# Optimization experiments

Hardware: AMD Instinct MI355X
Metric: run time of the kernel (lower is better)

The kernel has to match this reference:

```python
import jax, jax.numpy as jnp
from jax import lax
import numpy as np

D_MODEL = 1024
BATCH = 2
SEQ = 8192
DEPTH = 2
DEC_BATCH = 128
DEC_SEQ = 4
PAST_LEN = 8192
PAGE_SIZE = 128

N_EVEN = (DEPTH + 1) // 2
N_ODD = DEPTH // 2
N_MOD = 9
EPS = 1e-6
NEG = -1e30
GLA_HEADS = 4
GLA_DK = D_MODEL // 16
GLA_DV = D_MODEL // 8
GLA_GATE_RANK = 16
GLA_TAU = 16.0
GLA_CHUNK = 64
POOL_WINDOWS = (2, 4, 8, 16)
POOL_GROUP = D_MODEL // 8
POOL_WIDTH = len(POOL_WINDOWS) * POOL_GROUP
POOL_HIST = max(POOL_WINDOWS) - 1
MLA_HEADS = 8
MLA_Q_RANK = 3 * D_MODEL // 8
MLA_KV_RANK = D_MODEL // 4
MLA_NOPE = D_MODEL // 16
MLA_ROPE = D_MODEL // 32
MLA_V = D_MODEL // 16
MLA_SCALE = (MLA_NOPE + MLA_ROPE) ** -0.5
ROPE_BASE = 10000.0
Q_BLOCK = 128
CONV_WIDTH = 31
CONV_CH = D_MODEL // 2
CONV_HIST = CONV_WIDTH - 1
D_FF = 2816
EV_IN_SIZES = (GLA_HEADS * GLA_DK, GLA_HEADS * GLA_DK, GLA_HEADS * GLA_DV, GLA_HEADS * GLA_DV, GLA_GATE_RANK, POOL_WIDTH)
EV_IN = sum(EV_IN_SIZES)
EV_OUT = GLA_HEADS * GLA_DV + POOL_WIDTH
OD_IN_SIZES = (MLA_Q_RANK, MLA_KV_RANK, MLA_ROPE, 2 * CONV_CH)
OD_IN = sum(OD_IN_SIZES)
OD_OUT = MLA_HEADS * MLA_V + CONV_CH


def split_cols(z, sizes):
    idx = np.cumsum(sizes)[:-1].tolist()
    return jnp.split(z, idx, axis=-1)


def rmsnorm(x, g):
    xf = x.astype(jnp.float32)
    y = xf * lax.rsqrt(jnp.mean(xf * xf, axis=-1, keepdims=True) + EPS)
    return (y * g.astype(jnp.float32)).astype(x.dtype)


def layernorm(x, g, b):
    xf = x.astype(jnp.float32)
    mu = jnp.mean(xf, axis=-1, keepdims=True)
    var = jnp.mean(jnp.square(xf - mu), axis=-1, keepdims=True)
    y = (xf - mu) * lax.rsqrt(var + EPS)
    return (y * g.astype(jnp.float32) + b.astype(jnp.float32)).astype(x.dtype)


def rope(x, pos):
    half = x.shape[-1] // 2
    freqs = ROPE_BASE ** (-jnp.arange(half, dtype=jnp.float32) / half)
    ang = pos.astype(jnp.float32)[:, None] * freqs[None, :]
    shape = (pos.shape[0],) + (1,) * (x.ndim - 3) + (half,)
    cos = jnp.cos(ang).reshape(shape)
    sin = jnp.sin(ang).reshape(shape)
    xf = x.astype(jnp.float32)
    x1, x2 = xf[..., :half], xf[..., half:]
    return jnp.concatenate([x1 * cos - x2 * sin, x2 * cos + x1 * sin], axis=-1).astype(x.dtype)


def modulate(x, g, shift, scale):
    return rmsnorm(x, g) * (1.0 + scale[:, None, :]) + shift[:, None, :]


def swiglu(h, w1, w3, w2):
    return (jax.nn.silu(h @ w1) * (h @ w3)) @ w2


def gla_recurrence(q, k, v, log_a, s0):
    B, T, H, _ = q.shape
    DV = v.shape[-1]
    C = GLA_CHUNK if T % GLA_CHUNK == 0 else T
    n = T // C

    def chunks(t):
        return t.astype(jnp.float32).reshape(B, n, C, H, t.shape[-1]).transpose(1, 0, 3, 2, 4)

    causal = jnp.tril(jnp.ones((C, C), dtype=bool))

    def step(S, inp):
        qc, kc, vc, ac = inp
        b = jnp.cumsum(ac, axis=2)
        b_last = b[:, :, -1:, :]
        qi = qc * jnp.exp(b)
        ki = kc * jnp.exp(-b)
        att = jnp.where(causal, jnp.einsum('bhtk,bhsk->bhts', qi, ki), 0.0)
        o = jnp.einsum('bhtk,bhkv->bhtv', qi, S) + jnp.einsum('bhts,bhsv->bhtv', att, vc)
        S = jnp.exp(b_last)[:, :, 0, :, None] * S + jnp.einsum('bhsk,bhsv->bhkv', kc * jnp.exp(b_last - b), vc)
        return S, o

    S, o = lax.scan(step, s0.astype(jnp.float32), (chunks(q), chunks(k), chunks(v), chunks(log_a)))
    o = o.transpose(1, 0, 3, 2, 4).reshape(B, T, H, DV)
    return o.astype(v.dtype), S.astype(s0.dtype)


def pool_mix(u, hist, p0, pool_w, pool_scale):
    B, T, _ = u.shape
    L = POOL_HIST
    full = jnp.concatenate([hist, u], axis=1)
    cs = jnp.cumsum(full.astype(jnp.float32), axis=1)
    cs = jnp.concatenate([jnp.zeros((B, 1, POOL_WIDTH), jnp.float32), cs], axis=1)
    t = jnp.arange(T)
    means = []
    for g, w in enumerate(POOL_WINDOWS):
        sl = slice(g * POOL_GROUP, (g + 1) * POOL_GROUP)
        win = cs[:, L + 1:, sl] - cs[:, L + 1 - w:L + 1 - w + T, sl]
        cnt = jnp.minimum(p0 + t + 1, w).astype(jnp.float32)
        means.append(win / cnt[None, :, None])
    pooled = jnp.concatenate(means, axis=-1).astype(u.dtype) - u
    mixed = jnp.einsum('btgc,gcd->btgd', pooled.reshape(B, T, len(POOL_WINDOWS), POOL_GROUP), pool_w)
    return mixed.reshape(B, T, POOL_WIDTH) * pool_scale, full[:, -L:]


def even_mixer(h, s0, hist, p0, w_in, gate_w2, gate_b, out_norm, pool_w, pool_scale, w_out):
    B, T, _ = h.shape
    q, k, v, r, g_low, u = split_cols(h @ w_in, EV_IN_SIZES)
    log_a = jax.nn.log_sigmoid((g_low @ gate_w2 + gate_b).astype(jnp.float32)) / GLA_TAU
    hd = lambda t, d: t.reshape(B, T, GLA_HEADS, d)
    o, S = gla_recurrence(hd(q, GLA_DK) * (GLA_DK ** -0.5), hd(k, GLA_DK), hd(v, GLA_DV), hd(log_a, GLA_DK), s0)
    o = rmsnorm(o, out_norm.reshape(GLA_HEADS, GLA_DV)).reshape(B, T, GLA_HEADS * GLA_DV) * jax.nn.silu(r)
    pooled, hist_new = pool_mix(u, hist, p0, pool_w, pool_scale)
    y = jnp.concatenate([o, pooled], axis=-1) @ w_out
    return y, S, hist_new


def mla_scores(q_lat, q_rope, ckv, kr):
    s = jnp.einsum('bqhr,bkr->bhqk', q_lat, ckv, preferred_element_type=jnp.float32)
    s = s + jnp.einsum('bqhd,bkd->bhqk', q_rope, kr, preferred_element_type=jnp.float32)
    return s * MLA_SCALE


def mla_prompt(q_lat, q_rope, ckv, kr):
    B, T, H, R = q_lat.shape
    blk = Q_BLOCK if T % Q_BLOCK == 0 else T
    nb = T // blk
    kpos = jnp.arange(T)

    def one(args):
        ql, qr, qpos = args
        s = mla_scores(ql, qr, ckv, kr)
        s = jnp.where(kpos[None, :] <= qpos[:, None], s, NEG)
        p = jax.nn.softmax(s, axis=-1).astype(ckv.dtype)
        return jnp.einsum('bhqk,bkr->bqhr', p, ckv)

    to_blocks = lambda t: t.reshape((B, nb, blk) + t.shape[2:]).swapaxes(0, 1)
    out = lax.map(one, (to_blocks(q_lat), to_blocks(q_rope), kpos.reshape(nb, blk)))
    return out.swapaxes(0, 1).reshape(B, T, H, R)


def mla_sample(q_lat, q_rope, ckv, kr, past_ckv, past_kr):
    T = q_lat.shape[1]
    P = past_ckv.shape[1]
    s_past = mla_scores(q_lat, q_rope, past_ckv, past_kr)
    s_new = mla_scores(q_lat, q_rope, ckv, kr)
    s_new = jnp.where(jnp.tril(jnp.ones((T, T), dtype=bool)), s_new, NEG)
    p = jax.nn.softmax(jnp.concatenate([s_past, s_new], axis=-1), axis=-1).astype(ckv.dtype)
    return (jnp.einsum('bhqk,bkr->bqhr', p[..., :P], past_ckv)
            + jnp.einsum('bhqk,bkr->bqhr', p[..., P:], ckv))


def odd_mixer(h, conv_hist, p0, past, w_in, q_norm, w_uq, kv_norm, w_uk, w_uv,
              conv_w, conv_b, conv_norm_g, conv_norm_b, w_out):
    B, T, _ = h.shape
    cq, ckv_raw, kr_raw, glu = split_cols(h @ w_in, OD_IN_SIZES)
    pos = p0 + jnp.arange(T)
    q = (rmsnorm(cq, q_norm) @ w_uq).reshape(B, T, MLA_HEADS, MLA_NOPE + MLA_ROPE)
    q_nope, q_rope = q[..., :MLA_NOPE], rope(q[..., MLA_NOPE:], pos)
    q_lat = jnp.einsum('bthd,rhd->bthr', q_nope, w_uk)
    ckv = rmsnorm(ckv_raw, kv_norm)
    kr = rope(kr_raw, pos)
    if past is None:
        lat = mla_prompt(q_lat, q_rope, ckv, kr)
    else:
        lat = mla_sample(q_lat, q_rope, ckv, kr, past[0], past[1])
    attn = jnp.einsum('bthr,rhv->bthv', lat, w_uv).reshape(B, T, MLA_HEADS * MLA_V)
    a, gt = jnp.split(glu, 2, axis=-1)
    u = a * jax.nn.sigmoid(gt)
    full = jnp.concatenate([conv_hist, u], axis=1)
    cv = lax.conv_general_dilated(full, conv_w[:, None, :], window_strides=(1,), padding='VALID',
                                  dimension_numbers=('NWC', 'WIO', 'NWC'), feature_group_count=CONV_CH)
    cv = jax.nn.silu(layernorm(cv + conv_b, conv_norm_g, conv_norm_b))
    y = jnp.concatenate([attn, cv], axis=-1) @ w_out
    return y, ckv, kr, full[:, -CONV_HIST:]


def forward(x, c, p0, gla_init, pool_init, conv_init, mla_past, p):
    B = x.shape[0]
    new_gla, new_pool, new_ckv, new_kr, new_conv = [], [], [], [], []
    for layer in range(DEPTH):
        mod = (jax.nn.silu(c) @ p['ada_w'][layer] + p['ada_b'][layer]).reshape(B, N_MOD, D_MODEL)
        h = modulate(x, p['norm_g'][layer, 0], mod[:, 0], mod[:, 1])
        x = x + 0.5 * mod[:, 2][:, None, :] * swiglu(h, p['ffn_w1'][layer, 0], p['ffn_w3'][layer, 0], p['ffn_w2'][layer, 0])
        h = modulate(x, p['norm_g'][layer, 1], mod[:, 3], mod[:, 4])
        i = layer // 2
        if layer % 2 == 0:
            y, S, hist = even_mixer(h, gla_init[i], pool_init[i], p0, p['ev_w_in'][i], p['ev_gate_w2'][i], p['ev_gate_b'][i],
                                    p['ev_out_norm'][i], p['ev_pool_w'][i], p['ev_pool_scale'][i], p['ev_w_out'][i])
            new_gla.append(S)
            new_pool.append(hist)
        else:
            past = None if mla_past is None else mla_past[i]
            y, ckv, kr, chist = odd_mixer(h, conv_init[i], p0, past, p['od_w_in'][i], p['od_q_norm'][i], p['od_w_uq'][i],
                                          p['od_kv_norm'][i], p['od_w_uk'][i], p['od_w_uv'][i], p['od_conv_w'][i],
                                          p['od_conv_b'][i], p['od_conv_norm_g'][i], p['od_conv_norm_b'][i], p['od_w_out'][i])
            new_ckv.append(ckv)
            new_kr.append(kr)
            new_conv.append(chist)
        x = x + mod[:, 5][:, None, :] * y
        h = modulate(x, p['norm_g'][layer, 2], mod[:, 6], mod[:, 7])
        x = x + 0.5 * mod[:, 8][:, None, :] * swiglu(h, p['ffn_w1'][layer, 1], p['ffn_w3'][layer, 1], p['ffn_w2'][layer, 1])
    y = rmsnorm(x, p['final_norm'])
    return (y, jnp.stack(new_gla), jnp.stack(new_pool), jnp.stack(new_ckv), jnp.stack(new_kr), jnp.stack(new_conv))
# ... rest of the reference not shown
```

## Files before the change

kernel.hip:

```cpp
#include <hip/hip_runtime.h>
#include <cstdio>
#include <cstdint>
#define GAS __attribute__((address_space(1)))
#define LAS __attribute__((address_space(3)))
constexpr int DM = 1024, MP = 16384, MS = 512, MT = MP + MS, TP = 8192, NBAT = 130, FF = 2816;
constexpr int MODLD = 18432;
constexpr int ZE = 2304, ZO = 1792;
constexpr float QSCALE = 0.10206207261596577f * 1.4426950408889634f;
__device__ __forceinline__ int bidx(int row) { return row < MP ? (row >> 13) : 2 + ((row - MP) >> 2); }
__device__ __forceinline__ int posof(int row) { return row < MP ? (row & (TP - 1)) : TP + ((row - MP) & 3); }
__device__ __forceinline__ float bf2f(unsigned short b) { return __uint_as_float(((unsigned)b) << 16); }
__device__ __forceinline__ unsigned f2bf(float f) { unsigned u = __builtin_bit_cast(unsigned, f); return (u + 0x7fffu + ((u >> 16) & 1u)) >> 16; }
__device__ __forceinline__ unsigned pk2(float lo, float hi) { return f2bf(lo) | (f2bf(hi) << 16); }
__device__ __forceinline__ float sigmoidf_(float x) { return __builtin_amdgcn_rcpf(1.0f + __expf(-x)); }
__device__ __forceinline__ float siluf_(float x) { return x * __builtin_amdgcn_rcpf(1.0f + __expf(-x)); }
namespace pg8 {
#define PG8_LAS __attribute__((address_space(3)))
typedef unsigned short bf16_t;
typedef short bf16x8 __attribute__((ext_vector_type(8)));
typedef float f32x4 __attribute__((ext_vector_type(4)));
typedef unsigned u32x4 __attribute__((ext_vector_type(4)));
constexpr int BM = 256, BK = 64, HALF = 128, HTB = HALF * BK * 2  , STAGE_BYTES = 8 * HTB, NXCD = 8, WGM = 8;

__host__ __device__ __forceinline__ int lds_byte(int r, int c) { const int st = (r >> 4) * 2 + (c >> 5), rr = r & 15, cc = c & 31, ob = rr * 64 + cc * 2; return st * 1024 + (ob ^ (((ob >> 9) & 1) << 5)); }
// ... 180 lines not shown
    } else {
        PG8_STAGE(PG8_SB(0, 0), cB, voffB); PG8_STAGE(PG8_SA(0, 0), cA, voffA); PG8_STAGE(PG8_SB(0, 1), cB + hstepB, voffB); PG8_STAGE(PG8_SA(0, 1), cA + hstepA, voffA);
        if (wr == 1) PG8_BAR;
        PG8_WAIT_V(4); PG8_BAR;
        PG8_STAGE(PG8_SB(1, 0), cB + kstep, voffB); PG8_STAGE(PG8_SA(1, 0), cA + kstep, voffA); PG8_STAGE(PG8_SB(1, 1), cB + hstepB + kstep, voffB);
        PG8_WAIT_V(6); PG8_BAR;
    }
    for (;;) {
        const bool has_next = S.next(ui + 1, nxt);
        const char* nA = has_next ? (const char*)g.A + (size_t)nxt.pm * tstepA + (size_t)nxt.koff * 2 : cA; const char* nB = has_next ? (const char*)g.Bt + (size_t)nxt.pn * tstepB + (size_t)nxt.koff * 2 : cB;
        for (int t = 0; t < nt; t += 2) {
            const bool last = (t == nt - 2);
            const char* a1 = cA + (size_t)(t + 1) * kstep;
            const char* a2 = last ? nA : cA + (size_t)(t + 2) * kstep; const char* b2 = last ? nB : cB + (size_t)(t + 2) * kstep;
            const char* a3 = a2 + kstep; const char* b3 = b2 + kstep;
            if (last && has_next) S.a_ready(nxt);
            if constexpr (SP2) {
            PG8_LDB(B0, 0, 0); PG8_LDB(B1, 0, 1); PG8_SCHED; PG8_LDA(At, 0, 0); PG8_STAGE(PG8_SA(1, 1), a1 + hstepA, voffA);
            PG8_WAIT_V(8); PG8_WAIT_L(0); PG8_BAR; PG8_MMA(0, 0, At, B0); PG8_MMA(0, 1, At, B1); PG8_BAR; PG8_SCHED;
            PG8_LDA(At, 0, 1); PG8_STAGE(PG8_SB(0, 0), b2, voffB); PG8_STAGE(PG8_SB(0, 1), b2 + hstepB, voffB); PG8_STAGE(PG8_SA(0, 0), a2, voffA);
            PG8_WAIT_V(8); PG8_WAIT_L(0); PG8_BAR; PG8_MMA(1, 0, At, B0); PG8_MMA(1, 1, At, B1); PG8_BAR; PG8_SCHED;
            PG8_LDB(B0, 1, 0); PG8_LDB(B1, 1, 1); PG8_SCHED; PG8_LDA(At, 1, 0); PG8_STAGE(PG8_SA(0, 1), a2 + hstepA, voffA);
            PG8_WAIT_V(8); PG8_WAIT_L(0); PG8_BAR; PG8_MMA(0, 0, At, B0); PG8_MMA(0, 1, At, B1); PG8_BAR; PG8_SCHED;
            PG8_LDA(At, 1, 1); PG8_STAGE(PG8_SB(1, 0), b3, voffB); PG8_STAGE(PG8_SB(1, 1), b3 + hstepB, voffB); PG8_STAGE(PG8_SA(1, 0), a3, voffA);
            PG8_WAIT_V(8); PG8_WAIT_L(0); PG8_BAR; PG8_MMA(1, 0, At, B0); PG8_MMA(1, 1, At, B1); PG8_BAR; PG8_SCHED;
            } else {
            PG8_LDB(B0, 0, 0); PG8_SCHED; PG8_LDA(At, 0, 0); PG8_STAGE(PG8_SA(1, 1), a1 + hstepA, voffA);
            PG8_WAIT_L(8); PG8_BAR; PG8_WAIT_L(0); PG8_MMA(0, 0, At, B0); PG8_BAR; PG8_SCHED;
            PG8_LDB(B1, 0, 1); PG8_STAGE(PG8_SB(0, 0), b2, voffB);
            PG8_BAR; PG8_WAIT_L(0); PG8_MMA(0, 1, At, B1); PG8_BAR;
            PG8_LDA(At, 0, 1); PG8_STAGE(PG8_SA(0, 0), a2, voffA);
            PG8_BAR; PG8_WAIT_L(0); PG8_MMA(1, 0, At, B0); PG8_BAR; PG8_SCHED;
            PG8_STAGE(PG8_SB(0, 1), b2 + hstepB, voffB);
            PG8_WAIT_V(6); PG8_BAR; PG8_MMA(1, 1, At, B1); PG8_BAR;
            PG8_LDB(B0, 1, 0); PG8_SCHED; PG8_LDA(At, 1, 0); PG8_STAGE(PG8_SA(0, 1), a2 + hstepA, voffA);
            PG8_WAIT_L(8); PG8_BAR; PG8_WAIT_L(0); PG8_MMA(0, 0, At, B0); PG8_BAR; PG8_SCHED;
            PG8_LDB(B1, 1, 1); PG8_STAGE(PG8_SB(1, 0), b3, voffB);
            PG8_BAR; PG8_WAIT_L(0); PG8_MMA(0, 1, At, B1); PG8_BAR;
            PG8_LDA(At, 1, 1); PG8_STAGE(PG8_SA(1, 0), a3, voffA);
            PG8_BAR; PG8_WAIT_L(0); PG8_MMA(1, 0, At, B0); PG8_BAR; PG8_SCHED;
            PG8_STAGE(PG8_SB(1, 1), b3 + hstepB, voffB);
            PG8_WAIT_V(6); PG8_BAR; PG8_MMA(1, 1, At, B1); PG8_BAR;
            }
        }
        if constexpr (ALIGN_EPI) { if (wr == 0) PG8_BAR; }
        if constexpr (!Epi::AFTER_DRAIN) { E(acc, cur, wr, wc, fr, fq); S.done(cur); }
        if (!has_next) break;
#pragma unroll
        for (int a = 0; a < 2; ++a)
#pragma unroll
            for (int b = 0; b < 2; ++b)
#pragma unroll
                for (int m = 0; m < 4; ++m)
#pragma unroll
                    for (int n = 0; n < 2; ++n) acc[a][b][m][n] = (f32x4){0.f, 0.f, 0.f, 0.f};
        cur = nxt; cA = nA; cB = nB; ++ui;
        if constexpr (ALIGN_EPI) { if (wr == 1) PG8_BAR; }
    }
    PG8_WAIT_V(0);
    if constexpr (!ALIGN_EPI) { if (wr == 0) PG8_BAR; }
    PG8_BAR;
    if constexpr (Epi::AFTER_DRAIN) { E.fused(acc, cur, wr, wc, fr, fq, lds, wid, lane); S.done(cur); }
#undef PG8_SA
#undef PG8_SB
#undef PG8_STAGE
#undef PG8_LDA
#undef PG8_LDB
#undef PG8_MMA
#undef PG8_WAIT_V
#undef PG8_WAIT_L
#undef PG8_BAR
#undef PG8_SCHED
}
}
constexpr size_t MiB = 1u << 20;
constexpr size_t WS_CTL = 0, CTL_ZERO_BYTES = 1 * MiB;
constexpr size_t WS_W13T = 2 * MiB, W13T_STRIDE = 11 * MiB;
constexpr size_t WS_W2T = 46 * MiB, W2T_STRIDE = 5767168;
constexpr size_t WS_EVIN = 68 * MiB, WS_EVOUT = 73 * MiB, WS_ODIN = 75 * MiB, WS_ODOUT = 79 * MiB, WS_WUQ = 81 * MiB, WS_WKV = 82 * MiB;
constexpr size_t WS_ADAT = 83 * MiB, WS_SC = 119 * MiB, WS_RT = 120 * MiB, WS_MOD = 122 * MiB;
constexpr size_t WS_X = 140 * MiB, WS_H = 206 * MiB, WS_ACT = 239 * MiB, WS_Z = 330 * MiB, WS_OP = 405 * MiB;
constexpr size_t WS_US = 438 * MiB, WS_DS = 470 * MiB, WS_CQN = 471 * MiB, WS_CKVB = 484 * MiB, WS_KRB = 493 * MiB, WS_Q = 495 * MiB, WS_KV = 520 * MiB;
constexpr size_t WS_PART = 552 * MiB, WS_QD = 586 * MiB, WS_SLAB = 592 * MiB, WS_DUMMY = 616 * MiB, WS_BCS = 682 * MiB, WS_END = 698 * MiB;
constexpr int NSPLIT = 4, PART_F = 32 * 256 + 64;
constexpr size_t O_Y = 0, O_GLAP = 17301504, O_GLAS = O_GLAP + 65536, O_POOLP = O_GLAS + 4194304, O_POOLS = O_POOLP + 15360, O_CKV = O_POOLS + 983040,
                 O_KR = O_CKV + 4325376, O_CONVP = O_KR + 540672, O_CONVS = O_CONVP + 30720, O_END = O_CONVS + 1966080;
constexpr int CW_TMO = 0, CW_CODE = 1, CW_BAR = 4096;
constexpr int RING_BYTES = 131072, LDSCTL_OFF = RING_BYTES, MISC_OFF = LDSCTL_OFF + 320, LDS_BYTES = 147456;
constexpr int NWAVES = 8;

typedef unsigned short bf16;
typedef unsigned v4u __attribute__((ext_vector_type(4)));
typedef unsigned v2u __attribute__((ext_vector_type(2)));
typedef float f32x4 __attribute__((ext_vector_type(4)));
typedef float f32x2 __attribute__((ext_vector_type(2)));
typedef float f32x16 __attribute__((ext_vector_type(16)));
typedef short bf16x8 __attribute__((ext_vector_type(8)));
typedef short s16x4 __attribute__((ext_vector_type(4)));
typedef GAS unsigned gu32;
#define RLX_AGENT __ATOMIC_RELAXED, __HIP_MEMORY_SCOPE_AGENT
#define LDS_WAIT() asm volatile("s_waitcnt lgkmcnt(0)" ::: "memory")
#define VM_WAIT() asm volatile("s_waitcnt vmcnt(0)" ::: "memory")


#ifndef PROBE_DUP
#define PROBE_DUP 0u
#endif
__device__ __forceinline__ int opaque_int(int v) { asm volatile("" : "+s"(v)); return v; }
#define NREP(n) ((((PROBE_DUP) >> (n)) & 1u) ? opaque_int(2) : 1)


typedef short v4i16_t __attribute__((ext_vector_type(4)));
__device__ __forceinline__ s16x4 vtr(const LAS unsigned char* p) { return __builtin_bit_cast(s16x4, __builtin_amdgcn_ds_read_tr16_b64_v4i16((LAS v4i16_t*)p)); }
#define LBAR() asm volatile("s_waitcnt lgkmcnt(0)\n\ts_barrier" ::: "memory")
__device__ __forceinline__ float xhalf_max(float v) { auto rr = __builtin_amdgcn_permlane32_swap(__float_as_uint(v), __float_as_uint(v), false, false); return fmaxf(__uint_as_float(rr[0]), __uint_as_float(rr[1])); }
__device__ __forceinline__ float xhalf_sum(float v) { auto rr = __builtin_amdgcn_permlane32_swap(__float_as_uint(v), __float_as_uint(v), false, false); return __uint_as_float(rr[0]) + __uint_as_float(rr[1]); }
__device__ __forceinline__ int crow(int r, int hi) { return (r & 3) + 8 * (r >> 2) + 4 * hi; }
__device__ __forceinline__ bf16x8 pack8(const f32x16& p, int s8) {
    v4u w; w.x = pg8::cvt_pk_bf16(p[s8 + 0], p[s8 + 1]); w.y = pg8::cvt_pk_bf16(p[s8 + 2], p[s8 + 3]); w.z = pg8::cvt_pk_bf16(p[s8 + 4], p[s8 + 5]); w.w = pg8::cvt_pk_bf16(p[s8 + 6], p[s8 + 7]);
    return __builtin_bit_cast(bf16x8, w);
}

#define XB_TMO      128
#define XB_XCNT(j)  (256  + 64 * (j))
#define XB_XSUB(j)  (1280 + 64 * (j))
#define XB_XGEN(j)  (2304 + 64 * (j))
#define XB_TOP      3328
#define XB_TOPGEN   3392
#define XCD_BAR_WORDS 3456
#define XB_SPIN_CAP (1u << 18)

__device__ __forceinline__ unsigned xb_ld(unsigned* p)              { return __hip_atomic_load(p, __ATOMIC_RELAXED, __HIP_MEMORY_SCOPE_AGENT); }
__device__ __forceinline__ unsigned xb_add(unsigned* p, unsigned v) { return __hip_atomic_fetch_add(p, v, __ATOMIC_RELAXED, __HIP_MEMORY_SCOPE_AGENT); }
__device__ __forceinline__ unsigned xb_xcc_id() { return (unsigned)__builtin_amdgcn_s_getreg((3 << 11) | 20) & 0xFu; }
#define XB_SPIN(cond, bar) do { unsigned _sp = 0; while (cond) { __builtin_amdgcn_s_sleep(1); \
    if ((++_sp & 255u) == 0u) { if (xb_ld(&(bar)[XB_TMO])) break; if (_sp > XB_SPIN_CAP) { atomicAdd(&(bar)[XB_TMO], 1u); break; } } } } while (0)

struct XcdBarrier {
    unsigned* bar; unsigned x;
    volatile LAS unsigned* st;
};

__device__ __forceinline__ XcdBarrier xcd_barrier_post(unsigned* bar, volatile LAS unsigned* st) {
    XcdBarrier b; b.bar = bar; b.x = xb_xcc_id(); b.st = st;
    if (threadIdx.x == 0) (void)xb_add(&bar[XB_XCNT(b.x)], 1u);
    return b;
}
__device__ __forceinline__ void xcd_barrier_complete(unsigned* bar, unsigned x, unsigned& nloc, unsigned& nx) {
    const unsigned G = gridDim.x * gridDim.y * gridDim.z;
    unsigned sum, cnt, mine, sp = 0u;
    for (;;) {
        sum = 0u; cnt = 0u; mine = 0u;
#pragma unroll
        for (unsigned j = 0; j < 16; ++j) { const unsigned c = xb_ld(&bar[XB_XCNT(j)]); sum += c; cnt += (c > 0u) ? 1u : 0u; mine = (j == x) ? c : mine; }
        if (sum == G) break;
        __builtin_amdgcn_s_sleep(1);
        if ((++sp & 255u) == 0u) { if (xb_ld(&bar[XB_TMO])) break; if (sp > XB_SPIN_CAP) { atomicAdd(&bar[XB_TMO], 1u); break; } }
    }
    nloc = mine > 0u ? mine : 1u; nx = cnt > 0u ? cnt : 1u;
}

__device__ __forceinline__ void xcd_barrier(const XcdBarrier& b) {
    asm volatile("s_waitcnt vmcnt(0)" ::: "memory");
    __syncthreads();
    if (threadIdx.x == 0) {
        unsigned* bar = b.bar;
        __builtin_amdgcn_s_waitcnt(0);
// ... 416 lines not shown
        else if (u < N1 + N2 + N3) pool_prompt_unit(F, u - N1 - N2);
        else pool_sample_unit(F, A, u - N1 - N2 - N3);
    }
}
__device__ __forceinline__ void odd_rows(Frame& F, const Args& A) {
    const bf16* Z = WS_PTR(bf16, WS_Z); bf16* CQN = WS_PTR(bf16, WS_CQN); bf16* CKVB = WS_PTR(bf16, WS_CKVB); bf16* KRB = WS_PTR(bf16, WS_KRB); const float* rt = WS_PTR(float, WS_RT);
    const float* q_norm = (const float*)A.in[24]; const float* kv_norm = (const float*)A.in[26];
    const int gw = F.bx * NWAVES + F.wave, NGW = F.G * NWAVES, lane = F.lane;
    for (int row = gw; row < MT; row += NGW) {
        const bf16* zr = Z + (size_t)row * ZO;
        { float v[6]; float ss = 0.f;
#pragma unroll
          for (int j = 0; j < 3; ++j) { const unsigned w = *(const unsigned*)(zr + 2 * lane + 128 * j); v[2 * j] = bf2f((unsigned short)(w & 0xffffu)); v[2 * j + 1] = bf2f((unsigned short)(w >> 16)); ss += v[2 * j] * v[2 * j] + v[2 * j + 1] * v[2 * j + 1]; }
          const float rstd = 1.0f / sqrtf(wave_sum(ss) * (1.0f / 384.0f) + 1e-6f);
#pragma unroll
          for (int j = 0; j < 3; ++j) { const int c = 2 * lane + 128 * j; *(GAS unsigned*)(CQN + (size_t)row * 384 + c) = pk2(v[2 * j] * rstd * q_norm[c], v[2 * j + 1] * rstd * q_norm[c + 1]); } }
        { const v2u w = *(const v2u*)(zr + 384 + 4 * lane); f32x4 v = {bf2f((unsigned short)(w.x & 0xffffu)), bf2f((unsigned short)(w.x >> 16)), bf2f((unsigned short)(w.y & 0xffffu)), bf2f((unsigned short)(w.y >> 16))};
          const float ss = wave_sum((v[0] * v[0] + v[1] * v[1]) + (v[2] * v[2] + v[3] * v[3])); const float rstd = 1.0f / sqrtf(ss * (1.0f / 256.0f) + 1e-6f);
          const f32x4 o = (v * rstd) * *(const f32x4*)(kv_norm + 4 * lane);
          *(f32x4*)(F.out + O_CKV + (size_t)row * 256 + 4 * lane) = o;
          v2u ob; ob.x = pk2(o[0], o[1]); ob.y = pk2(o[2], o[3]); *(GAS v2u*)(CKVB + (size_t)row * 256 + 4 * lane) = ob; }
        if (lane < 16) { const float x1 = bf2f(zr[640 + lane]), x2 = bf2f(zr[640 + 16 + lane]); const f32x2 cs = *(const f32x2*)(rt + (size_t)posof(row) * 32 + 2 * lane);
          const float o1 = x1 * cs[0] - x2 * cs[1], o2 = x2 * cs[0] + x1 * cs[1];
          F.out[O_KR + (size_t)row * 32 + lane] = o1; F.out[O_KR + (size_t)row * 32 + 16 + lane] = o2;
          KRB[(size_t)row * 32 + lane] = (bf16)f2bf(o1); KRB[(size_t)row * 32 + 16 + lane] = (bf16)f2bf(o2); }
    }
}
template <bool SAMPLE> __device__ __forceinline__ void conv_unit(Frame& F, const Args& A, int unit) {
    constexpr int NTOK = SAMPLE ? 4 : 32, NR = NTOK + 30;
    const bf16* Z = WS_PTR(bf16, WS_Z); bf16* OP = WS_PTR(bf16, WS_OP);
    const float* conv_w = (const float*)A.in[29]; const float* conv_b = (const float*)A.in[30]; const float* ng = (const float*)A.in[31]; const float* nb = (const float*)A.in[32];
    int c = threadIdx.x; asm volatile("" : "+v"(c)); const int lane = c & 63, wave = __builtin_amdgcn_readfirstlane(c >> 6);
    LAS float* cvl = (LAS float*)F.lds;
    LAS float* stat = cvl + 32 * 512;
    const int b = SAMPLE ? unit : (unit >> 8), t0 = SAMPLE ? 0 : (unit & 255) * 32; const size_t rb = SAMPLE ? (size_t)(MP + 4 * b) : (size_t)b * TP;
    float u[NR];
    { bf16 av[NR], gv[NR];
#pragma unroll
      for (int rr = 0; rr < NR; ++rr) { const int t = t0 - 30 + rr; av[rr] = 0; gv[rr] = 0; u[rr] = 0.f;
          if (t >= 0) { const bf16* zr = Z + (rb + t) * ZO; av[rr] = zr[672 + c]; gv[rr] = zr[1184 + c]; }
          else if (SAMPLE) u[rr] = ((const float*)A.in[6])[((size_t)b * 30 + rr) * 512 + c]; }
#pragma unroll
      for (int rr = 0; rr < NR; ++rr) { const int t = t0 - 30 + rr; if (t >= 0) u[rr] = bf2f(av[rr]) * sigmoidf_(bf2f(gv[rr])); } }
    if (SAMPLE) { float* cs = F.out + O_CONVS + (size_t)b * 30 * 512;
#pragma unroll
        for (int i = 0; i < 30; ++i) cs[i * 512 + c] = u[4 + i]; }
    else if (t0 == TP - 32) { float* cp = F.out + O_CONVP + (size_t)b * 30 * 512;
#pragma unroll
        for (int i = 0; i < 30; ++i) cp[i * 512 + c] = u[32 + i]; }
    float cv[NTOK];
    { const float bias = conv_b[c];
#pragma unroll
      for (int tt = 0; tt < NTOK; ++tt) cv[tt] = bias;
#pragma unroll
      for (int j = 0; j < 31; ++j) { const float w = conv_w[j * 512 + c];
#pragma unroll
          for (int tt = 0; tt < NTOK; ++tt) cv[tt] += w * u[tt + j]; } }
#pragma unroll
    for (int tt = 0; tt < NTOK; ++tt) cvl[tt * 512 + c] = cv[tt];
    __syncthreads();
    for (int tt = wave; tt < NTOK; tt += NWAVES) { float s1 = 0.f, s2 = 0.f;
#pragma unroll
        for (int j = 0; j < 8; ++j) { const float x = cvl[tt * 512 + lane + 64 * j]; s1 += x; s2 += x * x; }
        s1 = wave_sum(s1); s2 = wave_sum(s2); const float mean = s1 * (1.0f / 512.0f); const float var = fmaxf(s2 * (1.0f / 512.0f) - mean * mean, 0.f);
        if (lane == 0) { stat[2 * tt] = mean; stat[2 * tt + 1] = 1.0f / sqrtf(var + 1e-6f); } }
    __syncthreads();
    const float gg = ng[c], bb = nb[c];
#pragma unroll
    for (int tt = 0; tt < NTOK; ++tt) { const float y = (cv[tt] - stat[2 * tt]) * stat[2 * tt + 1] * gg + bb;
        OP[(rb + t0 + tt) * DM + 512 + c] = (bf16)f2bf(siluf_(y)); }
    __syncthreads();
}
__device__ __forceinline__ void odd_thin_phase(Frame& F, const Args& A) {
    odd_rows(F, A);
    for (int u = F.bx; u < 512 + 128; u += F.G) { if (u < 512) conv_unit<false>(F, A, u); else conv_unit<true>(F, A, u - 512); }
}
constexpr int PA_KROW = 208, PA_VROW = 144, PA_VOFF = 64 * PA_KROW, PA_BUF = PA_VOFF + 64 * PA_VROW;
__device__ __forceinline__ void pattn_unit(Frame& F, int b, int h, int qb) {
    const bf16* Q = WS_PTR(bf16, WS_Q); const bf16* KV = WS_PTR(bf16, WS_KV); const bf16* KRB = WS_PTR(bf16, WS_KRB); bf16* OP = WS_PTR(bf16, WS_OP);
    int tid = threadIdx.x; asm volatile("" : "+v"(tid));
    const int lane = tid & 63, wid = __builtin_amdgcn_readfirstlane(tid >> 6), r32 = lane & 31, hi = lane >> 5;
    const size_t rb = (size_t)b * TP; const int q0w = 256 * qb + 32 * wid, NT = 4 * (qb + 1);
    LAS unsigned char* L = F.lds;
    const int skey = tid >> 3, sc = tid & 7, rkey = tid >> 2, rc = tid & 3;
    const bf16* gk = KV + (rb + skey) * 1024 + h * 64 + 8 * sc; const bf16* gv = gk + 512; const bf16* gr = KRB + (rb + rkey) * 32 + 8 * rc;
    const int lk = skey * PA_KROW + (sc << 4), lv = PA_VOFF + skey * PA_VROW + (sc << 4), lr = rkey * PA_KROW + ((8 + rc) << 4);
    v4u sk, sv, sr = {0u, 0u, 0u, 0u};
#define PA_LOAD(kt) do { sk = *(const v4u*)(gk + (size_t)(kt) * 64 * 1024); sv = *(const v4u*)(gv + (size_t)(kt) * 64 * 1024); if (tid < 256) sr = *(const v4u*)(gr + (size_t)(kt) * 64 * 32); } while (0)
#define PA_STORE(bufo) do { *(LAS v4u*)(L + (bufo) + lk) = sk; *(LAS v4u*)(L + (bufo) + lv) = sv; if (tid < 256) *(LAS v4u*)(L + (bufo) + lr) = sr; } while (0)
    PA_LOAD(0);
    bf16x8 qf[6];
    { const bf16* qp = Q + (rb + q0w + r32) * 768 + h * 96 + 8 * hi;
#pragma unroll
      for (int kk = 0; kk < 6; ++kk) qf[kk] = *(const bf16x8*)(qp + 16 * kk); }
    f32x16 o0 = {}, o1 = {}; float mrun = -1e30f, lrun = 0.f;
    PA_STORE(0);
    LBAR();
    const int aoffk = r32 * PA_KROW + (hi << 4);
    const int g = lane >> 4, i16 = lane & 15, hg = g >> 1;
    const int voff = PA_VOFF + (4 * hg + (i16 >> 2)) * PA_VROW + ((16 * (g & 1) + 4 * (i16 & 3)) << 1);
    for (int kt = 0; kt < NT; ++kt) {
        const int bufo = (kt & 1) * PA_BUF;
        if (kt + 1 < NT) PA_LOAD(kt + 1);
        if (64 * kt <= q0w + 31) {
            f32x16 p0 = {}, p1 = {};
            { bf16x8 ka[12];
#pragma unroll
              for (int kk = 0; kk < 6; ++kk) { ka[2 * kk] = *(const LAS bf16x8*)(L + bufo + aoffk + 32 * kk); ka[2 * kk + 1] = *(const LAS bf16x8*)(L + bufo + aoffk + 32 * PA_KROW + 32 * kk); }
#pragma unroll
              for (int kk = 0; kk < 6; ++kk) { p0 = __builtin_amdgcn_mfma_f32_32x32x16_bf16(ka[2 * kk], qf[kk], p0, 0, 0, 0); p1 = __builtin_amdgcn_mfma_f32_32x32x16_bf16(ka[2 * kk + 1], qf[kk], p1, 0, 0, 0); } }
            s16x4 vlo[8], vhi[8];
#pragma unroll
            for (int hf = 0; hf < 2; ++hf)
#pragma unroll
                for (int s = 0; s < 2; ++s)
#pragma unroll
                    for (int dt = 0; dt < 2; ++dt) { const int a0 = bufo + voff + (32 * hf + 16 * s) * PA_VROW + 64 * dt; vlo[(hf * 2 + s) * 2 + dt] = vtr(L + a0); vhi[(hf * 2 + s) * 2 + dt] = vtr(L + a0 + 8 * PA_VROW); }
            if (64 * kt + 63 > q0w) { const int qq = q0w + r32;
#pragma unroll
                for (int r = 0; r < 16; ++r) { const int key = 64 * kt + crow(r, hi); if (key > qq) p0[r] = -INFINITY; if (key + 32 > qq) p1[r] = -INFINITY; } }
            float mt = fmaxf(p0[0], p1[0]);
#pragma unroll
            for (int r = 1; r < 16; ++r) mt = fmaxf(mt, fmaxf(p0[r], p1[r]));
            mt = xhalf_max(mt);
            const float mnew = fmaxf(mrun, mt), alpha = __builtin_amdgcn_exp2f(mrun - mnew); mrun = mnew;
            float rs = 0.f;
#pragma unroll
            for (int r = 0; r < 16; ++r) { p0[r] = __builtin_amdgcn_exp2f(p0[r] - mnew); p1[r] = __builtin_amdgcn_exp2f(p1[r] - mnew); rs += p0[r] + p1[r]; }
            rs = xhalf_sum(rs); lrun = lrun * alpha + rs;
#pragma unroll
            for (int r = 0; r < 16; ++r) { o0[r] *= alpha; o1[r] *= alpha; }
#pragma unroll
            for (int hf = 0; hf < 2; ++hf)
#pragma unroll
                for (int s = 0; s < 2; ++s) { const bf16x8 pb = pack8(hf ? p1 : p0, 8 * s);
#pragma unroll
                    for (int dt = 0; dt < 2; ++dt) { const s16x4 lo = vlo[(hf * 2 + s) * 2 + dt], hh = vhi[(hf * 2 + s) * 2 + dt];
                        const bf16x8 va = {lo[0], lo[1], lo[2], lo[3], hh[0], hh[1], hh[2], hh[3]};
                        if (dt == 0) o0 = __builtin_amdgcn_mfma_f32_32x32x16_bf16(va, pb, o0, 0, 0, 0); else o1 = __builtin_amdgcn_mfma_f32_32x32x16_bf16(va, pb, o1, 0, 0, 0); } }
        }
        if (kt + 1 < NT) PA_STORE(((kt + 1) & 1) * PA_BUF);
        LBAR();
    }
#undef PA_LOAD
#undef PA_STORE
    const float rl = 1.0f / lrun;
    bf16* op = OP + (rb + q0w + r32) * DM + h * 64;
#pragma unroll
    for (int dt = 0; dt < 2; ++dt)
#pragma unroll
        for (int rq = 0; rq < 4; ++rq) { const f32x16& o = dt ? o1 : o0; v2u w; w.x = pk2(o[4 * rq] * rl, o[4 * rq + 1] * rl); w.y = pk2(o[4 * rq + 2] * rl, o[4 * rq + 3] * rl);
            *(GAS v2u*)(op + 32 * dt + 8 * rq + 4 * hi) = w; }
}

constexpr int DT_ROW = 592, DT_TILE = 64 * DT_ROW, DT_QOFF = 2 * DT_TILE, DT_QN = DT_QOFF + 32 * DT_ROW, DT_ML = 133120;
__device__ __forceinline__ void dattn_unit(Frame& F, const Args& A, int unit) {
    const bf16* Q = WS_PTR(bf16, WS_Q); float* PART = WS_PTR(float, WS_PART) + (size_t)unit * PART_F; float* QD = WS_PTR(float, WS_QD);
    const float* cckv = (const float*)A.in[4]; const float* ckr = (const float*)A.in[5]; const int* ptab = (const int*)A.in[7]; const float* w_uk = (const float*)A.in[27];
    int tid = threadIdx.x; asm volatile("" : "+v"(tid));
    const int lane = tid & 63, wid = __builtin_amdgcn_readfirstlane(tid >> 6), r32 = lane & 31, hi = lane >> 5, b = unit / NSPLIT, sp = unit % NSPLIT;
    LAS unsigned char* L = F.lds; LAS float* qn = (LAS float*)(L + DT_QN); LAS float* ml = (LAS float*)(L + DT_ML);
    const f32x4* dummy = (const f32x4*)WS_PTR(float, WS_DUMMY);
    LAS int* pidl = (LAS int*)(L + DT_ML + 2048);
    constexpr int NPG = 64 / NSPLIT, NTL = 2 * NPG;
    if (tid < NPG) pidl[tid] = ptab[b * 64 + sp * NPG + tid];
    __syncthreads();
    f32x4 st0[9], st1[9];
    const int wofs = (tid >> 6) * DT_ROW + (tid & 63) * 8, wofr = (tid >> 3) * DT_ROW + 512 + (tid & 7) * 8;
#define DT_LOAD(tl, st) do { const int t_ = (tl); const bool real_ = t_ < NTL; const int pid = pidl[real_ ? (t_ >> 1) : 0]; \
        const f32x4* pc = real_ ? (const f32x4*)(cckv + ((size_t)pid * 128 + (t_ & 1) * 64) * 256) : dummy; const f32x4* pr = real_ ? (const f32x4*)(ckr + ((size_t)pid * 128 + (t_ & 1) * 64) * 32) : dummy; \
        _Pragma("unroll") for (int i = 0; i < 8; ++i) st[i] = __builtin_nontemporal_load(pc + tid + 512 * i); \
        st[8] = __builtin_nontemporal_load(pr + tid); } while (0)
#define DT_STORE(bufo, st) do { _Pragma("unroll") for (int i = 0; i < 8; ++i) { v2u w_; w_.x = pg8::cvt_pk_bf16(st[i][0], st[i][1]); w_.y = pg8::cvt_pk_bf16(st[i][2], st[i][3]); *(LAS v2u*)(L + (bufo) + wofs + i * 8 * DT_ROW) = w_; } \
        { v2u w_; w_.x = pg8::cvt_pk_bf16(st[8][0], st[8][1]); w_.y = pg8::cvt_pk_bf16(st[8][2], st[8][3]); *(LAS v2u*)(L + (bufo) + wofr) = w_; } } while (0)
    DT_LOAD(0, st0); DT_LOAD(1, st1);
    { const int t = tid >> 7, c6 = (tid & 127) * 6;
      const bf16* qp = Q + (size_t)(MP + 4 * b + t) * 768 + c6;
#pragma unroll
      for (int e = 0; e < 6; ++e) { const int c = c6 + e, hh = c / 96, d = c % 96; const bf16 v = qp[e];
          if (d < 64) qn[(t * 8 + hh) * 64 + d] = bf2f(v);
          else { const int q = t * 8 + hh, col = 256 + (d - 64); *(LAS bf16*)(L + DT_QOFF + q * DT_ROW + col * 2) = v;
                 if (sp == 0) QD[((size_t)b * 32 + q) * 288 + col] = bf2f(v); } } }
    __syncthreads();
    { const int hh = tid >> 6, rr = tid & 63;
#pragma unroll 1
      for (int j = 0; j < 4; ++j) { const int r = rr + 64 * j; const f32x4* wp = (const f32x4*)(w_uk + ((size_t)r * 8 + hh) * 64); float a0 = 0.f, a1 = 0.f, a2 = 0.f, a3 = 0.f;
#pragma unroll 4
          for (int d4 = 0; d4 < 16; ++d4) { const f32x4 w = wp[d4];
              const f32x4 x0 = *(const LAS f32x4*)(qn + (0 * 8 + hh) * 64 + 4 * d4), x1 = *(const LAS f32x4*)(qn + (1 * 8 + hh) * 64 + 4 * d4), x2 = *(const LAS f32x4*)(qn + (2 * 8 + hh) * 64 + 4 * d4), x3 = *(const LAS f32x4*)(qn + (3 * 8 + hh) * 64 + 4 * d4);
              a0 += (w[0] * x0[0] + w[1] * x0[1]) + (w[2] * x0[2] + w[3] * x0[3]); a1 += (w[0] * x1[0] + w[1] * x1[1]) + (w[2] * x1[2] + w[3] * x1[3]);
              a2 += (w[0] * x2[0] + w[1] * x2[1]) + (w[2] * x2[2] + w[3] * x2[3]); a3 += (w[0] * x3[0] + w[1] * x3[1]) + (w[2] * x3[2] + w[3] * x3[3]); }
          const float av[4] = {a0, a1, a2, a3};
#pragma unroll
          for (int t = 0; t < 4; ++t) { const int q = t * 8 + hh; *(LAS bf16*)(L + DT_QOFF + q * DT_ROW + r * 2) = (bf16)f2bf(av[t]);
              if (sp == 0) QD[((size_t)b * 32 + q) * 288 + r] = av[t]; } } }
    DT_STORE(0, st0);
    LBAR();
    DT_LOAD(2, st0);
    bf16x8 qf[18];
#pragma unroll
    for (int kk = 0; kk < 18; ++kk) qf[kk] = *(const LAS bf16x8*)(L + DT_QOFF + (lane & 31) * DT_ROW + ((lane >> 5) << 4) + 32 * kk);
    const int kh = wid & 1, dq = wid >> 1, g = lane >> 4, i16 = lane & 15, hg = g >> 1;
    f32x16 o0 = {}, o1 = {}; float mrun = -1e30f, lrun = 0.f;
    const int arow = (32 * kh + r32) * DT_ROW + (hi << 4);
    const int voff = (32 * kh + 4 * hg + (i16 >> 2)) * DT_ROW + ((64 * dq + 16 * (g & 1) + 4 * (i16 & 3)) << 1);
#define DT_ITER(tl, bufo, bufn, stn, DOSTORE, DOLOAD) do { \
        f32x16 p = {}; \
_Pragma("unroll") \
        for (int g6 = 0; g6 < 3; ++g6) { bf16x8 ka[6]; \
_Pragma("unroll") \
            for (int j = 0; j < 6; ++j) ka[j] = *(const LAS bf16x8*)(L + bufo + arow + 32 * (6 * g6 + j)); \
_Pragma("unroll") \
            for (int j = 0; j < 6; ++j) p = __builtin_amdgcn_mfma_f32_32x32x16_bf16(ka[j], qf[6 * g6 + j], p, 0, 0, 0); } \
        s16x4 vlo[4], vhi[4]; \
_Pragma("unroll") \
        for (int s = 0; s < 2; ++s) \
_Pragma("unroll") \
            for (int dt = 0; dt < 2; ++dt) { const int a0 = bufo + voff + 16 * s * DT_ROW + 64 * dt; vlo[2 * s + dt] = vtr(L + a0); vhi[2 * s + dt] = vtr(L + a0 + 8 * DT_ROW); } \
        float mt = p[0]; \
_Pragma("unroll") \
        for (int r = 1; r < 16; ++r) mt = fmaxf(mt, p[r]); \
        mt = xhalf_max(mt); \
        const float mnew = fmaxf(mrun, mt), alpha = __builtin_amdgcn_exp2f(mrun - mnew); mrun = mnew; \
        float rs = 0.f; \
_Pragma("unroll") \
        for (int r = 0; r < 16; ++r) { p[r] = __builtin_amdgcn_exp2f(p[r] - mnew); rs += p[r]; } \
// ... 230 lines not shown
```

Measured before the change: 2.536 ms.

## Deepen prefetch in prompt attention, use lazy softmax rescale, halve decode splits

Result: faster. 2.476 ms (median of 2 runs) (-2.4%).

```diff
diff --git a/kernel.hip b/kernel.hip
--- a/kernel.hip
+++ b/kernel.hip
@@ -286,7 +286,7 @@
 constexpr size_t WS_X = 140 * MiB, WS_H = 206 * MiB, WS_ACT = 239 * MiB, WS_Z = 330 * MiB, WS_OP = 405 * MiB;
 constexpr size_t WS_US = 438 * MiB, WS_DS = 470 * MiB, WS_CQN = 471 * MiB, WS_CKVB = 484 * MiB, WS_KRB = 493 * MiB, WS_Q = 495 * MiB, WS_KV = 520 * MiB;
 constexpr size_t WS_PART = 552 * MiB, WS_QD = 586 * MiB, WS_SLAB = 592 * MiB, WS_DUMMY = 616 * MiB, WS_BCS = 682 * MiB, WS_END = 698 * MiB;
-constexpr int NSPLIT = 4, PART_F = 32 * 256 + 64;
+constexpr int NSPLIT = 2, PART_F = 32 * 256 + 64;
 constexpr size_t O_Y = 0, O_GLAP = 17301504, O_GLAS = O_GLAP + 65536, O_POOLP = O_GLAS + 4194304, O_POOLS = O_POOLP + 15360, O_CKV = O_POOLS + 983040,
                  O_KR = O_CKV + 4325376, O_CONVP = O_KR + 540672, O_CONVS = O_CONVP + 30720, O_END = O_CONVS + 1966080;
 constexpr int CW_TMO = 0, CW_CODE = 1, CW_BAR = 4096;
@@ -869,66 +869,69 @@
     const int lane = tid & 63, wid = __builtin_amdgcn_readfirstlane(tid >> 6), r32 = lane & 31, hi = lane >> 5;
     const size_t rb = (size_t)b * TP; const int q0w = 256 * qb + 32 * wid, NT = 4 * (qb + 1);
     LAS unsigned char* L = F.lds;
-    const int skey = tid >> 3, sc = tid & 7, rkey = tid >> 2, rc = tid & 3;
+    const int skey = tid >> 3, sc = tid & 7, rkey = (tid & 255) >> 2, rc = tid & 3;
     const bf16* gk = KV + (rb + skey) * 1024 + h * 64 + 8 * sc; const bf16* gv = gk + 512; const bf16* gr = KRB + (rb + rkey) * 32 + 8 * rc;
     const int lk = skey * PA_KROW + (sc << 4), lv = PA_VOFF + skey * PA_VROW + (sc << 4), lr = rkey * PA_KROW + ((8 + rc) << 4);
-    v4u sk, sv, sr = {0u, 0u, 0u, 0u};
-#define PA_LOAD(kt) do { sk = *(const v4u*)(gk + (size_t)(kt) * 64 * 1024); sv = *(const v4u*)(gv + (size_t)(kt) * 64 * 1024); if (tid < 256) sr = *(const v4u*)(gr + (size_t)(kt) * 64 * 32); } while (0)
-#define PA_STORE(bufo) do { *(LAS v4u*)(L + (bufo) + lk) = sk; *(LAS v4u*)(L + (bufo) + lv) = sv; if (tid < 256) *(LAS v4u*)(L + (bufo) + lr) = sr; } while (0)
-    PA_LOAD(0);
+    v4u skA, svA, srA, skB, svB, srB;
+#define PA_LOAD(kt, X) do { const int t_ = (kt) < NT ? (kt) : NT - 1; sk##X = *(const v4u*)(gk + (size_t)t_ * 64 * 1024); sv##X = *(const v4u*)(gv + (size_t)t_ * 64 * 1024); sr##X = *(const v4u*)(gr + (size_t)t_ * 64 * 32); } while (0)
+#define PA_STORE(bufo, X) do { *(LAS v4u*)(L + (bufo) + lk) = sk##X; *(LAS v4u*)(L + (bufo) + lv) = sv##X; if (tid < 256) *(LAS v4u*)(L + (bufo) + lr) = sr##X; } while (0)
+    PA_LOAD(0, A); PA_LOAD(1, B);
     bf16x8 qf[6];
     { const bf16* qp = Q + (rb + q0w + r32) * 768 + h * 96 + 8 * hi;
 #pragma unroll
       for (int kk = 0; kk < 6; ++kk) qf[kk] = *(const bf16x8*)(qp + 16 * kk); }
-    f32x16 o0 = {}, o1 = {}; float mrun = -1e30f, lrun = 0.f;
-    PA_STORE(0);
+    f32x16 o0 = {}, o1 = {}, negm = {}; float mref = 0.f, lrun = 0.f;
+    PA_STORE(0, A);
     LBAR();
+    PA_LOAD(2, A);
     const int aoffk = r32 * PA_KROW + (hi << 4);
     const int g = lane >> 4, i16 = lane & 15, hg = g >> 1;
     const int voff = PA_VOFF + (4 * hg + (i16 >> 2)) * PA_VROW + ((16 * (g & 1) + 4 * (i16 & 3)) << 1);
-    for (int kt = 0; kt < NT; ++kt) {
-        const int bufo = (kt & 1) * PA_BUF;
-        if (kt + 1 < NT) PA_LOAD(kt + 1);
-        if (64 * kt <= q0w + 31) {
-            f32x16 p0 = {}, p1 = {};
-            { bf16x8 ka[12];
-#pragma unroll
-              for (int kk = 0; kk < 6; ++kk) { ka[2 * kk] = *(const LAS bf16x8*)(L + bufo + aoffk + 32 * kk); ka[2 * kk + 1] = *(const LAS bf16x8*)(L + bufo + aoffk + 32 * PA_KROW + 32 * kk); }
-#pragma unroll
-              for (int kk = 0; kk < 6; ++kk) { p0 = __builtin_amdgcn_mfma_f32_32x32x16_bf16(ka[2 * kk], qf[kk], p0, 0, 0, 0); p1 = __builtin_amdgcn_mfma_f32_32x32x16_bf16(ka[2 * kk + 1], qf[kk], p1, 0, 0, 0); } }
-            s16x4 vlo[8], vhi[8];
-#pragma unroll
-            for (int hf = 0; hf < 2; ++hf)
-#pragma unroll
-                for (int s = 0; s < 2; ++s)
-#pragma unroll
-                    for (int dt = 0; dt < 2; ++dt) { const int a0 = bufo + voff + (32 * hf + 16 * s) * PA_VROW + 64 * dt; vlo[(hf * 2 + s) * 2 + dt] = vtr(L + a0); vhi[(hf * 2 + s) * 2 + dt] = vtr(L + a0 + 8 * PA_VROW); }
-            if (64 * kt + 63 > q0w) { const int qq = q0w + r32;
-#pragma unroll
-                for (int r = 0; r < 16; ++r) { const int key = 64 * kt + crow(r, hi); if (key > qq) p0[r] = -INFINITY; if (key + 32 > qq) p1[r] = -INFINITY; } }
-            float mt = fmaxf(p0[0], p1[0]);
-#pragma unroll
-            for (int r = 1; r < 16; ++r) mt = fmaxf(mt, fmaxf(p0[r], p1[r]));
-            mt = xhalf_max(mt);
-            const float mnew = fmaxf(mrun, mt), alpha = __builtin_amdgcn_exp2f(mrun - mnew); mrun = mnew;
-            float rs = 0.f;
-#pragma unroll
-            for (int r = 0; r < 16; ++r) { p0[r] = __builtin_amdgcn_exp2f(p0[r] - mnew); p1[r] = __builtin_amdgcn_exp2f(p1[r] - mnew); rs += p0[r] + p1[r]; }
-            rs = xhalf_sum(rs); lrun = lrun * alpha + rs;
-#pragma unroll
-            for (int r = 0; r < 16; ++r) { o0[r] *= alpha; o1[r] *= alpha; }
-#pragma unroll
-            for (int hf = 0; hf < 2; ++hf)
-#pragma unroll
-                for (int s = 0; s < 2; ++s) { const bf16x8 pb = pack8(hf ? p1 : p0, 8 * s);
-#pragma unroll
-                    for (int dt = 0; dt < 2; ++dt) { const s16x4 lo = vlo[(hf * 2 + s) * 2 + dt], hh = vhi[(hf * 2 + s) * 2 + dt];
-                        const bf16x8 va = {lo[0], lo[1], lo[2], lo[3], hh[0], hh[1], hh[2], hh[3]};
-                        if (dt == 0) o0 = __builtin_amdgcn_mfma_f32_32x32x16_bf16(va, pb, o0, 0, 0, 0); else o1 = __builtin_amdgcn_mfma_f32_32x32x16_bf16(va, pb, o1, 0, 0, 0); } }
-        }
-        if (kt + 1 < NT) PA_STORE(((kt + 1) & 1) * PA_BUF);
-        LBAR();
-    }
+#define PA_ITER(kt, bufo, bufn, X) do { \
+        if (64 * (kt) <= q0w + 31) { \
+ \
+            f32x16 p0 = negm, p1 = negm; \
+            { bf16x8 ka[12]; \
+_Pragma("unroll") \
+              for (int kk = 0; kk < 6; ++kk) { ka[2 * kk] = *(const LAS bf16x8*)(L + bufo + aoffk + 32 * kk); ka[2 * kk + 1] = *(const LAS bf16x8*)(L + bufo + aoffk + 32 * PA_KROW + 32 * kk); } \
+_Pragma("unroll") \
+              for (int kk = 0; kk < 6; ++kk) { p0 = __builtin_amdgcn_mfma_f32_32x32x16_bf16(ka[2 * kk], qf[kk], p0, 0, 0, 0); p1 = __builtin_amdgcn_mfma_f32_32x32x16_bf16(ka[2 * kk + 1], qf[kk], p1, 0, 0, 0); } } \
+            s16x4 vlo[8], vhi[8]; \
+_Pragma("unroll") \
+            for (int hf = 0; hf < 2; ++hf) \
+_Pragma("unroll") \
+                for (int s = 0; s < 2; ++s) \
+_Pragma("unroll") \
+                    for (int dt = 0; dt < 2; ++dt) { const int a0 = bufo + voff + (32 * hf + 16 * s) * PA_VROW + 64 * dt; vlo[(hf * 2 + s) * 2 + dt] = vtr(L + a0); vhi[(hf * 2 + s) * 2 + dt] = vtr(L + a0 + 8 * PA_VROW); } \
+            if (64 * (kt) + 63 > q0w) { const int qq = q0w + r32; \
+_Pragma("unroll") \
+                for (int r = 0; r < 16; ++r) { const int key = 64 * (kt) + crow(r, hi); if (key > qq) p0[r] = -INFINITY; if (key + 32 > qq) p1[r] = -INFINITY; } } \
+            float mt = fmaxf(fmaxf(p0[0], p1[0]), fmaxf(p0[1], p1[1])); \
+_Pragma("unroll") \
+            for (int r = 2; r < 16; r += 2) mt = fmaxf(fmaxf(mt, fmaxf(p0[r], p1[r])), fmaxf(p0[r + 1], p1[r + 1])); \
+            mt = xhalf_max(mt); \
+            if ((kt) == 0 || __any(mt > 8.0f)) { \
+                const float dl = ((kt) == 0) ? mt : fmaxf(mt, 0.f), alpha = ((kt) == 0) ? 1.0f : __builtin_amdgcn_exp2f(-dl); mref += dl; lrun *= alpha; \
+_Pragma("unroll") \
+                for (int r = 0; r < 16; ++r) { p0[r] -= dl; p1[r] -= dl; o0[r] *= alpha; o1[r] *= alpha; negm[r] = -mref; } } \
+            float rs = 0.f; \
+_Pragma("unroll") \
+            for (int r = 0; r < 16; ++r) { p0[r] = __builtin_amdgcn_exp2f(p0[r]); p1[r] = __builtin_amdgcn_exp2f(p1[r]); rs += p0[r] + p1[r]; } \
+            lrun += xhalf_sum(rs); \
+_Pragma("unroll") \
+            for (int hf = 0; hf < 2; ++hf) \
+_Pragma("unroll") \
+                for (int s = 0; s < 2; ++s) { const bf16x8 pb = pack8(hf ? p1 : p0, 8 * s); \
+_Pragma("unroll") \
+                    for (int dt = 0; dt < 2; ++dt) { const s16x4 lo = vlo[(hf * 2 + s) * 2 + dt], hh = vhi[(hf * 2 + s) * 2 + dt]; \
+                        const bf16x8 va = {lo[0], lo[1], lo[2], lo[3], hh[0], hh[1], hh[2], hh[3]}; \
+                        if (dt == 0) o0 = __builtin_amdgcn_mfma_f32_32x32x16_bf16(va, pb, o0, 0, 0, 0); else o1 = __builtin_amdgcn_mfma_f32_32x32x16_bf16(va, pb, o1, 0, 0, 0); } } \
+        } \
+        if ((kt) + 1 < NT) PA_STORE(bufn, X); \
+        LBAR(); \
+        PA_LOAD((kt) + 3, X); } while (0)
+    for (int kt = 0; kt < NT; kt += 2) { PA_ITER(kt, 0, PA_BUF, B); PA_ITER(kt + 1, PA_BUF, 0, A); }
+#undef PA_ITER
 #undef PA_LOAD
 #undef PA_STORE
     const float rl = 1.0f / lrun;
```
